# Kernel optimization log

Hardware: AMD Instinct MI355X
Metric: run time of the kernel (lower is better)

Reference implementation:

```python
"""Hybrid chunk-causal streaming-encoder block (Griffin-style gated parallel merge).

One layer: pre-RMSNorm -> single combined input projection whose columns feed
  A) differential attention (8 heads, QK-norm, partial rotary, block-causal chunk mask),
  B) multi-scale causal pooling mixer (4 channel groups, trailing windows 2/4/8/16),
  C) cross-attention into 256 memory tokens (4 heads, QK-norm),
  plus three per-channel sigmoid gate logits (one D_MODEL-wide gate per branch).
Each branch is projected to D_MODEL, gated, summed, then one output projection.
Then pre-RMSNorm -> gated MLP with causal depthwise conv (width 3) between up-projection and activation.

Inputs:  x (BATCH, SEQ, D_MODEL) float32, mem (BATCH, 256, D_MODEL) float32, weights.
Output:  (BATCH, SEQ, D_MODEL).
"""
import math
import jax, jax.numpy as jnp
from jax import lax
import numpy as np

D_MODEL = 4096
BATCH = 2
SEQ = 8192
DEPTH = 1

CHUNK = 64
Q_BLOCK = 128
EPS = 1e-6
ROPE_THETA = 500000.0

DA_HEADS = 8
DA_QK_DIM = D_MODEL // 32
DA_V_DIM = 2 * DA_QK_DIM
DA_WIDTH = DA_HEADS * DA_V_DIM
DA_QK_WIDTH = DA_HEADS * 2 * DA_QK_DIM
ROPE_DIM = DA_QK_DIM // 4

POOL_WINDOWS = (2, 4, 8, 16)
POOL_GROUPS = len(POOL_WINDOWS)
POOL_WIDTH = D_MODEL // 4
POOL_GDIM = POOL_WIDTH // POOL_GROUPS

MEM_LEN = 256
MEM_HEADS = 4
MEM_HEAD_DIM = D_MODEL // 16
MEM_WIDTH = MEM_HEADS * MEM_HEAD_DIM

N_BRANCHES = 3
IN_WIDTH = 3 * DA_QK_WIDTH + POOL_WIDTH + MEM_WIDTH + N_BRANCHES * D_MODEL

D_FF = ((8 * D_MODEL // 3 + 255) // 256) * 256
CONV_W = 3


def rmsnorm(x, g):
    xf = x.astype(jnp.float32)
    y = xf * lax.rsqrt(jnp.mean(xf * xf, axis=-1, keepdims=True) + EPS)
    return y.astype(x.dtype) * g


def rope_tables(seq):
    pos = jnp.arange(seq, dtype=jnp.float32)
    inv = ROPE_THETA ** (-jnp.arange(0, ROPE_DIM, 2, dtype=jnp.float32) / ROPE_DIM)
    ang = pos[:, None] * inv[None, :]
    return jnp.cos(ang), jnp.sin(ang)


def partial_rope(x, cos, sin):
    half = ROPE_DIM // 2
    c = cos[:, None, None, :].astype(x.dtype)
    s = sin[:, None, None, :].astype(x.dtype)
    x1 = x[..., :half]
    x2 = x[..., half:ROPE_DIM]
    rot = jnp.concatenate([x1 * c - x2 * s, x2 * c + x1 * s], axis=-1)
    return jnp.concatenate([rot, x[..., ROPE_DIM:]], axis=-1)


def diff_attention(q, k, v, lam, g_subln, lambda_init):
    b, s = q.shape[0], q.shape[1]
    nblk = s // Q_BLOCK
    scale = DA_QK_DIM ** -0.5
    key_chunk = jnp.arange(s) // CHUNK
    qb = q.reshape(b, nblk, Q_BLOCK, DA_HEADS, 2, DA_QK_DIM).transpose(1, 0, 2, 3, 4, 5)
    neg = jnp.finfo(jnp.float32).min

    def block(args):
        qblk, i = args
        q_chunk = (i * Q_BLOCK + jnp.arange(Q_BLOCK)) // CHUNK
        allowed = key_chunk[None, :] <= q_chunk[:, None]
        sc = jnp.einsum('bqhcd,bkhcd->bhcqk', qblk, k).astype(jnp.float32) * scale
        sc = jnp.where(allowed, sc, neg)
        p = jax.nn.softmax(sc, axis=-1)
        a = p[:, :, 0] - lam * p[:, :, 1]
        return jnp.einsum('bhqk,bkhd->bqhd', a.astype(v.dtype), v)

    o = lax.map(block, (qb, jnp.arange(nblk)))
    o = o.transpose(1, 0, 2, 3, 4).reshape(b, s, DA_HEADS, DA_V_DIM)
    o = rmsnorm(o, g_subln) * (1.0 - lambda_init)
    return o.reshape(b, s, DA_WIDTH)


def pool_mixer(u, w_pool, pool_scale):
    b, s = u.shape[0], u.shape[1]
    ug = u.reshape(b, s, POOL_GROUPS, POOL_GDIM)
    cs = jnp.cumsum(ug.astype(jnp.float32), axis=1)
    cs_pad = jnp.pad(cs, ((0, 0), (1, 0), (0, 0), (0, 0)))
    win = jnp.array(POOL_WINDOWS, dtype=jnp.int32)
    t = jnp.arange(s, dtype=jnp.int32)[:, None]
    lo = jnp.maximum(t + 1 - win[None, :], 0)
    gidx = jnp.arange(POOL_GROUPS)[None, :]
    lower = cs_pad[:, lo, gidx, :]
    cnt = jnp.minimum(t + 1, win[None, :]).astype(jnp.float32)
    mean = (cs_pad[:, 1:] - lower) / cnt[None, :, :, None]
    y = (mean - ug.astype(jnp.float32)).astype(u.dtype)
    y = jnp.einsum('bsgi,gio->bsgo', y, w_pool) * pool_scale
    return y.reshape(b, s, POOL_WIDTH)


def mem_attention(qm, mem, g_mem, w_mkv, g_qm, g_km):
    b, s = qm.shape[0], qm.shape[1]
    q = rmsnorm(qm.reshape(b, s, MEM_HEADS, MEM_HEAD_DIM), g_qm)
    kv = (rmsnorm(mem, g_mem) @ w_mkv).reshape(b, mem.shape[1], 2, MEM_HEADS, MEM_HEAD_DIM)
    k = rmsnorm(kv[:, :, 0], g_km)
    v = kv[:, :, 1]
    sc = jnp.einsum('bshd,bmhd->bhsm', q, k).astype(jnp.float32) * (MEM_HEAD_DIM ** -0.5)
    p = jax.nn.softmax(sc, axis=-1).astype(v.dtype)
    o = jnp.einsum('bhsm,bmhd->bshd', p, v)
    return o.reshape(b, s, MEM_WIDTH)


def conv_ffn(h, w_up, conv_w, conv_b, w_down):
    u = h @ w_up
    up = jnp.pad(u, ((0, 0), (CONV_W - 1, 0), (0, 0)))
    s = u.shape[1]
    u = up[:, 0:s] * conv_w[0] + up[:, 1:s + 1] * conv_w[1] + up[:, 2:s + 2] * conv_w[2] + conv_b
    gate, val = jnp.split(u, 2, axis=-1)
    return (jax.nn.silu(gate) * val) @ w_down


def setup_inputs(seed: int = 0) -> dict:
    key = jax.random.key(seed)
    ks = jax.random.split(key, 32)
    f32 = jnp.float32
    nrm = lambda k, shape, scale: jax.random.normal(k, shape, f32) * scale
    gain = lambda k, shape: 1.0 + 0.1 * jax.random.normal(k, shape, f32)
    L = DEPTH
    return {
        "x": nrm(ks[0], (BATCH, SEQ, D_MODEL), 1.0),
        "mem": nrm(ks[1], (BATCH, MEM_LEN, D_MODEL), 1.0),
        "g_attn_norm": gain(ks[2], (L, D_MODEL)),
        "w_in": nrm(ks[3], (L, D_MODEL, IN_WIDTH), D_MODEL ** -0.5),
        "g_qa": gain(ks[4], (L, DA_QK_DIM)),
        "g_ka": gain(ks[5], (L, DA_QK_DIM)),
        "lam_q1": nrm(ks[6], (L, DA_QK_DIM), 0.1),
        "lam_k1": nrm(ks[7], (L, DA_QK_DIM), 0.1),
        "lam_q2": nrm(ks[8], (L, DA_QK_DIM), 0.1),
        "lam_k2": nrm(ks[9], (L, DA_QK_DIM), 0.1),
        "g_subln": gain(ks[10], (L, DA_V_DIM)),
        "w_pool": nrm(ks[11], (L, POOL_GROUPS, POOL_GDIM, POOL_GDIM), POOL_GDIM ** -0.5),
        "pool_scale": gain(ks[12], (L, POOL_GROUPS, POOL_GDIM)),
        "g_mem": gain(ks[13], (L, D_MODEL)),
        "w_mkv": nrm(ks[14], (L, D_MODEL, 2 * MEM_WIDTH), D_MODEL ** -0.5),
        "g_qm": gain(ks[15], (L, MEM_HEAD_DIM)),
        "g_km": gain(ks[16], (L, MEM_HEAD_DIM)),
        "w_a": nrm(ks[17], (L, DA_WIDTH, D_MODEL), DA_WIDTH ** -0.5),
        "w_b": nrm(ks[18], (L, POOL_WIDTH, D_MODEL), POOL_WIDTH ** -0.5),
        "w_c": nrm(ks[19], (L, MEM_WIDTH, D_MODEL), MEM_WIDTH ** -0.5),
        "w_o": nrm(ks[20], (L, D_MODEL, D_MODEL), D_MODEL ** -0.5),
        "g_ffn_norm": gain(ks[21], (L, D_MODEL)),
        "w_up": nrm(ks[22], (L, D_MODEL, 2 * D_FF), D_MODEL ** -0.5),
        "conv_w": nrm(ks[23], (L, CONV_W, 2 * D_FF), CONV_W ** -0.5),
        "conv_b": nrm(ks[24], (L, 2 * D_FF), 0.01),
        "w_down": nrm(ks[25], (L, D_FF, D_MODEL), D_FF ** -0.5),
    }


def reference(x, mem, g_attn_norm, w_in, g_qa, g_ka, lam_q1, lam_k1, lam_q2, lam_k2,
              g_subln, w_pool, pool_scale, g_mem, w_mkv, g_qm, g_km, w_a, w_b, w_c,
              w_o, g_ffn_norm, w_up, conv_w, conv_b, w_down):
    b, s = x.shape[0], x.shape[1]
    cos, sin = rope_tables(s)
    splits = np.cumsum([DA_QK_WIDTH, DA_QK_WIDTH, DA_QK_WIDTH, POOL_WIDTH, MEM_WIDTH]).tolist()
    for l in range(DEPTH):
        lambda_init = 0.8 - 0.6 * math.exp(-0.3 * l)
        h = rmsnorm(x, g_attn_norm[l])
        proj = h @ w_in[l]
        qa, ka, va, up, qm, gl = jnp.split(proj, splits, axis=-1)
        qa = partial_rope(rmsnorm(qa.reshape(b, s, DA_HEADS, 2, DA_QK_DIM), g_qa[l]), cos, sin)
        ka = partial_rope(rmsnorm(ka.reshape(b, s, DA_HEADS, 2, DA_QK_DIM), g_ka[l]), cos, sin)
        va = va.reshape(b, s, DA_HEADS, DA_V_DIM)
        lam = (jnp.exp(jnp.sum(lam_q1[l].astype(jnp.float32) * lam_k1[l].astype(jnp.float32)))
               - jnp.exp(jnp.sum(lam_q2[l].astype(jnp.float32) * lam_k2[l].astype(jnp.float32)))
               + lambda_init)
        ya = diff_attention(qa, ka, va, lam, g_subln[l], lambda_init)
        yb = pool_mixer(up, w_pool[l], pool_scale[l])
        yc = mem_attention(qm, mem, g_mem[l], w_mkv[l], g_qm[l], g_km[l])
        gates = jax.nn.sigmoid(gl.reshape(b, s, N_BRANCHES, D_MODEL))
        merged = (gates[:, :, 0] * (ya @ w_a[l]) + gates[:, :, 1] * (yb @ w_b[l])
                  + gates[:, :, 2] * (yc @ w_c[l]))
        x = x + merged @ w_o[l]
        x = x + conv_ffn(rmsnorm(x, g_ffn_norm[l]), w_up[l], conv_w[l], conv_b[l], w_down[l])
    return x
```

## Files before the change

kernel.hip:

```cpp
#include <hip/hip_runtime.h>
#include <cstdio>
#include <cstdint>

#define LAS __attribute__((address_space(3)))
#define GAS __attribute__((address_space(1)))
typedef unsigned short bf16_t;
typedef short bf16x8 __attribute__((ext_vector_type(8)));
typedef short s16x4 __attribute__((ext_vector_type(4)));
typedef float f32x2 __attribute__((ext_vector_type(2)));
typedef float f32x4 __attribute__((ext_vector_type(4)));
typedef float f32x16 __attribute__((ext_vector_type(16)));
typedef unsigned u32x2 __attribute__((ext_vector_type(2)));
typedef unsigned u32x4 __attribute__((ext_vector_type(4)));
typedef __bf16 bf16x2_t __attribute__((ext_vector_type(2)));
typedef int v8i32 __attribute__((ext_vector_type(8)));

constexpr int BATCH = 2, SEQ = 8192, DMODEL = 4096, MTOK = BATCH * SEQ;
constexpr int NIN = 20480, DFF = 11008, NUP = 2 * DFF, MEMLEN = 256, MROWS = BATCH * MEMLEN;
constexpr float EPS = 1e-6f, LOG2E = 1.4426950408889634f;
constexpr float LAMBDA_INIT = 0.2f;
constexpr int NWAVES = 8;

constexpr size_t MiB = 1u << 20;
constexpr size_t WS_CTL = 0, CTL_ZERO_BYTES = 32768;
constexpr size_t WS_WUP = 2 * MiB;
constexpr size_t WS_WDOWN = 174 * MiB;
constexpr size_t WS_WIN = 260 * MiB;
constexpr size_t WS_WG8 = 324 * MiB;
constexpr size_t DO_H8 = 128 * MiB;
constexpr size_t WS_WA = 420 * MiB;
constexpr size_t WS_WB = 436 * MiB;
constexpr size_t WS_WC = 444 * MiB;
constexpr size_t WS_WO = 452 * MiB;
constexpr size_t WS_WMKV = 484 * MiB;
constexpr size_t WS_WPOOL = 500 * MiB;
constexpr size_t WS_KVM = 501 * MiB;
constexpr size_t WS_HM = 503 * MiB;
constexpr size_t WS_QA = 508 * MiB, WS_KA = 572 * MiB, WS_VA = 636 * MiB;
constexpr size_t WS_UP = 700 * MiB, WS_QM = 732 * MiB;
constexpr size_t WS_GL = 764 * MiB;
constexpr size_t WS_YP = 1148 * MiB;
constexpr size_t WS_MERGED = 508 * MiB;
constexpr size_t WS_X1B = 260 * MiB;
constexpr size_t WS_ACT = 852 * MiB;
constexpr size_t WS_SSQ = 1196 * MiB;
constexpr size_t WS_HALO = 1200 * MiB;
constexpr size_t WS_WBF = 960 * MiB;
constexpr size_t WS_WPF = 968 * MiB;
constexpr size_t WS_END = 1222 * MiB;
constexpr size_t DO_YA = 192 * MiB, DO_YB = 128 * MiB, DO_YC = 160 * MiB;
constexpr size_t WS_RS1 = 1 * MiB;

constexpr int CW_TMO = 0;
constexpr int CW_BAR = 4096;
constexpr int CW_P0A = 64;

constexpr int RING_OFF = 0, RING_BYTES = 131072;
constexpr int LDSCTL_OFF = RING_BYTES, MISC_OFF = LDSCTL_OFF + 320;
constexpr int WSF_OFF = RING_BYTES + 1024;
constexpr int XCH_OFF = RING_BYTES + 4096;
constexpr int RSTD_OFF = RING_BYTES + 12288;
constexpr int LDS_BYTES = 155648;

__device__ __forceinline__ float bflo(unsigned w) { return __uint_as_float(w << 16); }
__device__ __forceinline__ float bfhi(unsigned w) { return __uint_as_float(w & 0xffff0000u); }
__device__ __forceinline__ unsigned pk2(float lo, float hi) { f32x2 v = {lo, hi}; bf16x2_t b = __builtin_convertvector(v, bf16x2_t); return __builtin_bit_cast(unsigned, b); }
__device__ __forceinline__ float sigmoidf_fast(float a) { return __builtin_amdgcn_rcpf(1.0f + __builtin_amdgcn_exp2f(-LOG2E * a)); }
template <int K> __device__ __forceinline__ float sx(float v) { return __int_as_float(__builtin_amdgcn_ds_swizzle(__float_as_int(v), (K << 10) | 0x1f)); }
__device__ __forceinline__ float sum32x(float v) { auto rr = __builtin_amdgcn_permlane32_swap(__float_as_uint(v), __float_as_uint(v), false, false); return __uint_as_float(rr[0]) + __uint_as_float(rr[1]); }
__device__ __forceinline__ float max32x(float v) { auto rr = __builtin_amdgcn_permlane32_swap(__float_as_uint(v), __float_as_uint(v), false, false); return fmaxf(__uint_as_float(rr[0]), __uint_as_float(rr[1])); }
__device__ __forceinline__ float wave_sum(float v) { v += sx<1>(v); v += sx<2>(v); v += sx<4>(v); v += sx<8>(v); v += sx<16>(v); return sum32x(v); }
__device__ __forceinline__ float wave_max(float v) { v = fmaxf(v, sx<1>(v)); v = fmaxf(v, sx<2>(v)); v = fmaxf(v, sx<4>(v)); v = fmaxf(v, sx<8>(v)); v = fmaxf(v, sx<16>(v)); return max32x(v); }
__device__ __forceinline__ void unpack8(const u32x4 w, float (&f)[8]) { f[0] = bflo(w.x); f[1] = bfhi(w.x); f[2] = bflo(w.y); f[3] = bfhi(w.y); f[4] = bflo(w.z); f[5] = bfhi(w.z); f[6] = bflo(w.w); f[7] = bfhi(w.w); }
__device__ __forceinline__ unsigned pk4_fp8(float a, float b, float c, float d) { int p = __builtin_amdgcn_cvt_pk_fp8_f32(a, b, 0, false); p = __builtin_amdgcn_cvt_pk_fp8_f32(c, d, p, true); return (unsigned)p; }
__device__ __forceinline__ void gate_unpack8(const u32x2 w, float (&f)[8]) { f[0] = (float)(w.x & 0xffu); f[1] = (float)((w.x >> 8) & 0xffu); f[2] = (float)((w.x >> 16) & 0xffu); f[3] = (float)(w.x >> 24);
                                                                            f[4] = (float)(w.y & 0xffu); f[5] = (float)((w.y >> 8) & 0xffu); f[6] = (float)((w.y >> 16) & 0xffu); f[7] = (float)(w.y >> 24); }
#define LDS_WAIT() asm volatile("s_waitcnt lgkmcnt(0)" ::: "memory")
#define VM_WAIT() asm volatile("s_waitcnt vmcnt(0)" ::: "memory")

namespace pg8 {
constexpr int BM = 256, BK = 64, HALF = 128, HTB = HALF * BK * 2, STAGE_BYTES = 8 * HTB, NXCD = 8, WGM = 8;
__host__ __device__ __forceinline__ int lds_byte(int r, int c) { const int st = (r >> 4) * 2 + (c >> 5), rr = r & 15, cc = c & 31, ob = rr * 64 + cc * 2; return st * 1024 + (ob ^ (((ob >> 9) & 1) << 5)); }
__host__ __device__ __forceinline__ void stage_rc(int b, int& R, int& C) { const int st = b / 1024, sb = b % 1024, swz = sb ^ (((sb >> 9) & 1) << 5); R = (st >> 1) * 16 + swz / 64; C = (st & 1) * 32 + (swz % 64) / 2; }
// ... 321 lines not shown
                const f32x4 w1z = (fr == 0) ? w1 : (f32x4){0.f, 0.f, 0.f, 0.f}, w0z = (fr < 2) ? w0 : (f32x4){0.f, 0.f, 0.f, 0.f};
#pragma unroll
                for (int ai = 0; ai < 2; ++ai) {
                    const bool has = (wr == 1) || (ai == 1);
                    const int pai = (wr == 1) ? ai : 0, pwr = (wr == 1) ? 0 : 1;
                    f32x4 P = (f32x4){0.f, 0.f, 0.f, 0.f};
                    if (has && fr >= 14) P = xch[((((pai * 2 + pwr) * 4 + wc) * 2 + (fr - 14)) * 4 + fq) * 4 + bj * 2 + n];
#pragma unroll
                    for (int m = 3; m >= 0; --m) {
                        const f32x4 cur = acc[ai][bj][m][n]; const f32x4 prv = (m > 0) ? acc[ai][bj][m - 1][n] : P; f32x4 y;
#pragma unroll
                        for (int e = 0; e < 4; ++e) {
                            float t = w2[e] * cur[e] + bb[e];
                            asm("v_fmac_f32_dpp %0, %1, %2 row_shr:1 row_mask:0xf bank_mask:0xf bound_ctrl:1" : "+v"(t) : "v"(cur[e]), "v"(w1[e]));
                            asm("v_fmac_f32_dpp %0, %1, %2 row_shr:2 row_mask:0xf bank_mask:0xf bound_ctrl:1" : "+v"(t) : "v"(cur[e]), "v"(w0[e]));
                            asm("v_fmac_f32_dpp %0, %1, %2 row_ror:1 row_mask:0xf bank_mask:0xf" : "+v"(t) : "v"(prv[e]), "v"(w1z[e]));
                            asm("v_fmac_f32_dpp %0, %1, %2 row_ror:2 row_mask:0xf bank_mask:0xf" : "+v"(t) : "v"(prv[e]), "v"(w0z[e]));
                            y[e] = t; }
                        acc[ai][bj][m][n] = y; } }
                asm volatile("" ::: "memory");
#pragma unroll
                for (int ai = 0; ai < 2; ++ai)
#pragma unroll
                    for (int m = 0; m < 4; ++m) asm volatile("" : "+v"(acc[ai][bj][m][n]));
            }
#undef CW_LOAD
        const int row0 = u.pm * BM + wr * 64 + fr;
#pragma unroll
        for (int ai = 0; ai < 2; ++ai)
#pragma unroll
            for (int m = 0; m < 4; ++m) { f32x4 y0, y1;
#pragma unroll
                for (int e = 0; e < 4; ++e) { const float g0 = acc[ai][0][m][0][e], g1 = acc[ai][0][m][1][e];
                    y0[e] = g0 * sigmoidf_fast(g0) * acc[ai][1][m][0][e]; y1[e] = g1 * sigmoidf_fast(g1) * acc[ai][1][m][1][e]; }
                u32x4 w; w.x = pk2(y0[0], y0[1]); w.y = pk2(y0[2], y0[3]); w.z = pk2(y1[0], y1[1]); w.w = pk2(y1[2], y1[3]);
                *(u32x4*)(act + (size_t)(row0 + ai * HALF + m * 16) * DFF + ch) = w; }
    }
};

struct Seg { const char* A; const char* B; int lda, ldb, nt; };
struct Gemm1 {
    static constexpr int NSEG = 1; static constexpr bool FP8 = false, UNIFORM = true;
    const bf16_t* A; const bf16_t* Bt; int lda, ldb, K, a_pn_off;
    __device__ __forceinline__ Seg seg(const Unit& u, int) const { Seg s; s.A = (const char*)(A + (size_t)u.pm * BM * lda + (size_t)u.pn * a_pn_off); s.B = (const char*)(Bt + (size_t)u.pn * BM * ldb); s.lda = lda; s.ldb = ldb; s.nt = K / BK; return s; }
};
struct Gemm8 {
    static constexpr int NSEG = 1; static constexpr bool FP8 = true, UNIFORM = true;
    const unsigned char* A; const unsigned char* Bt; int kbytes;
    __device__ __forceinline__ Seg seg(const Unit& u, int) const { Seg s; s.A = (const char*)(A + (size_t)u.pm * BM * kbytes); s.B = (const char*)(Bt + (size_t)u.pn * BM * kbytes); s.lda = kbytes / 2; s.ldb = kbytes / 2; s.nt = kbytes / 128; return s; }
};
struct Gemm3 {
    static constexpr int NSEG = 3; static constexpr bool FP8 = false, UNIFORM = false;
    const bf16_t* A[3]; const bf16_t* Bt[3]; int K[3];
    __device__ __forceinline__ Seg seg(const Unit& u, int i) const { const bf16_t* a = i == 0 ? A[0] : (i == 1 ? A[1] : A[2]); const bf16_t* b = i == 0 ? Bt[0] : (i == 1 ? Bt[1] : Bt[2]); const int k = i == 0 ? K[0] : (i == 1 ? K[1] : K[2]);
        Seg s; s.A = (const char*)(a + (size_t)u.pm * BM * k); s.B = (const char*)(b + (size_t)u.pn * BM * k); s.lda = k; s.ldb = k; s.nt = k / BK; return s; }
};

template <class Epi, class Sched, class GemmT>
__device__ __forceinline__ void gemm_phase(LAS unsigned char* lds, const GemmT& g, const Sched& S, const Epi& E, const int wid) {
    int lane = (int)__builtin_amdgcn_mbcnt_hi(~0u, __builtin_amdgcn_mbcnt_lo(~0u, 0u)); asm volatile("" : "+v"(lane));
    const int tid = wid * 64 + lane, wr = wid >> 2, wc = wid & 3, fr = lane & 15, fq = lane >> 4;
    constexpr int NSEG = GemmT::NSEG;
    int RA[2], RB[2], CC[2];
#pragma unroll
    for (int i = 0; i < 2; ++i) { int R, C; stage_rc2(tid * 16 + i * 8192, R, C); RA[i] = R; RB[i] = Epi::PERM ? ((R & ~31) + perm32(R & 31)) : R; CC[i] = C; }
    const size_t kstep = (size_t)(BK * 2);
    const unsigned ldsw = (unsigned)wid * 1024u;
// ... 375 lines not shown
        }
    }
    __syncthreads();
}

__device__ __forceinline__ void transpose_item(const float* W, int N, int k0, int nsrc0, bf16_t* WT, int ldt, int ndst0, LAS float* scr, int lane, const float* kscale = nullptr) {
    float wv[32];
#pragma unroll
    for (int i = 0; i < 32; ++i) wv[i] = __builtin_nontemporal_load(&W[(size_t)(k0 + 2 * i + (lane >> 5)) * N + nsrc0 + (lane & 31)]);
#pragma unroll
    for (int i = 0; i < 32; ++i) { const int kk = 2 * i + (lane >> 5); const float sc = kscale ? kscale[k0 + kk] : 1.0f; scr[kk * 33 + (lane & 31)] = wv[i] * sc; }
    LDS_WAIT(); asm volatile("" ::: "memory");
    const int c = lane & 7;
#pragma unroll
    for (int j = 0; j < 4; ++j) { const int n = (lane >> 3) + 8 * j; const LAS float* s = scr + (8 * c) * 33 + n;
        u32x4 o; o.x = pk2(s[0 * 33], s[1 * 33]); o.y = pk2(s[2 * 33], s[3 * 33]); o.z = pk2(s[4 * 33], s[5 * 33]); o.w = pk2(s[6 * 33], s[7 * 33]);
        *(GAS u32x4*)(WT + (size_t)(ndst0 + n) * ldt + k0 + 8 * c) = o; }
    LDS_WAIT(); asm volatile("" ::: "memory");
}
__device__ __forceinline__ void transpose_item_fp8(const float* W, int N, int k0, int nsrc0, unsigned char* WT8, int ldt, int ndst0, LAS float* scr, int lane, float scale) {
    float wv[32];
#pragma unroll
    for (int i = 0; i < 32; ++i) wv[i] = __builtin_nontemporal_load(&W[(size_t)(k0 + 2 * i + (lane >> 5)) * N + nsrc0 + (lane & 31)]);
#pragma unroll
    for (int i = 0; i < 32; ++i) { const int kk = 2 * i + (lane >> 5); scr[kk * 33 + (lane & 31)] = wv[i] * scale; }
    LDS_WAIT(); asm volatile("" ::: "memory");
    const int c = lane & 7;
#pragma unroll
    for (int j = 0; j < 4; ++j) { const int n = (lane >> 3) + 8 * j; const LAS float* s = scr + (8 * c) * 33 + n;
        u32x2 o; o.x = pk4_fp8(s[0 * 33], s[1 * 33], s[2 * 33], s[3 * 33]); o.y = pk4_fp8(s[4 * 33], s[5 * 33], s[6 * 33], s[7 * 33]);
        *(GAS u32x2*)(WT8 + (size_t)(ndst0 + n) * ldt + k0 + 8 * c) = o; }
    LDS_WAIT(); asm volatile("" ::: "memory");
}
__device__ __forceinline__ void ti_load(float (&wv)[32], const float* W, int N, int k0, int nsrc0, int lane) {
#pragma unroll
    for (int i = 0; i < 32; ++i) wv[i] = __builtin_nontemporal_load(&W[(size_t)(k0 + 2 * i + (lane >> 5)) * N + nsrc0 + (lane & 31)]);
}
__device__ __forceinline__ void ti_finish(const float (&wv)[32], int k0, bf16_t* WT, int ldt, int ndst0, LAS float* scr, int lane, const float* kscale) {
#pragma unroll
    for (int i = 0; i < 32; ++i) { const int kk = 2 * i + (lane >> 5); scr[kk * 33 + (lane & 31)] = wv[i] * kscale[k0 + kk]; }
    LDS_WAIT(); asm volatile("" ::: "memory");
    const int c = lane & 7;
#pragma unroll
    for (int j = 0; j < 4; ++j) { const int n = (lane >> 3) + 8 * j; const LAS float* sp = scr + (8 * c) * 33 + n;
        u32x4 o; o.x = pk2(sp[0 * 33], sp[1 * 33]); o.y = pk2(sp[2 * 33], sp[3 * 33]); o.z = pk2(sp[4 * 33], sp[5 * 33]); o.w = pk2(sp[6 * 33], sp[7 * 33]);
        *(GAS u32x4*)(WT + (size_t)(ndst0 + n) * ldt + k0 + 8 * c) = o; }
    LDS_WAIT(); asm volatile("" ::: "memory");
}
__constant__ unsigned char QB_TAB[15][5] = {
    {59, 34, 33, 5, 3}, {58, 38, 32, 4, 2}, {61, 35, 31, 6, 1}, {60, 37, 30, 7, 0}, {63, 36, 29, 8, 255}, {62, 39, 26, 9, 255}, {57, 40, 28, 10, 255}, {56, 41, 27, 11, 255},
    {55, 42, 25, 12, 255}, {54, 43, 24, 13, 255}, {53, 44, 23, 14, 255}, {52, 45, 22, 15, 255}, {51, 46, 21, 16, 255}, {50, 47, 20, 17, 255}, {49, 48, 19, 18, 255}};

__device__ __forceinline__ void tr_plain(const float* W, int K, int N, bf16_t* WT, LAS float* scr, int r, int lane) {
    const int nblk = N / 32, kb = r / nblk, nb = r % nblk;
    transpose_item(W, N, 64 * kb, 32 * nb, WT, K, 32 * nb, scr, lane);
}
__device__ __forceinline__ void rms_row_4096(const float* xrow, const float* g, bf16_t* orow, int lane, unsigned char* qrow = nullptr, float* rs_out = nullptr) {
    const GAS f32x4* xr = (const GAS f32x4*)xrow + lane; const GAS f32x4* gr = (const GAS f32x4*)g + lane;
    f32x4 v[16]; float s = 0.f;
#pragma unroll
    for (int j = 0; j < 16; ++j) { v[j] = __builtin_nontemporal_load(xr + 64 * j); s += (v[j].x * v[j].x + v[j].y * v[j].y) + (v[j].z * v[j].z + v[j].w * v[j].w); }
    const float rstd = 1.f / sqrtf(wave_sum(s) * (1.f / 4096.f) + EPS);
    if (rs_out != nullptr && lane == 0) *rs_out = rstd;
    GAS u32x2* o8 = (GAS u32x2*)orow + lane;
#pragma unroll
    for (int j = 0; j < 16; ++j) { const f32x4 gg = gr[64 * j]; const float y0 = v[j].x * rstd * gg.x, y1 = v[j].y * rstd * gg.y, y2 = v[j].z * rstd * gg.z, y3 = v[j].w * rstd * gg.w;
        u32x2 w; if (rs_out != nullptr) { w.x = pk2(v[j].x, v[j].y); w.y = pk2(v[j].z, v[j].w); } else { w.x = pk2(y0, y1); w.y = pk2(y2, y3); }
        o8[64 * j] = w;
        if (qrow) ((GAS unsigned*)qrow + lane)[64 * j] = pk4_fp8(y0, y1, y2, y3); }
}
__constant__ float ROPE_INV2PI[16] = {1.5915494309e-01f, 7.0086521588e-02f, 3.0863763405e-02f, 1.3591370636e-02f, 5.9851857127e-03f, 2.6356758987e-03f, 1.1606636412e-03f, 5.1111750454e-04f,
                                      2.2507907904e-04f, 9.9117309369e-05f, 4.3647952793e-05f, 1.9221100685e-05f, 8.4643308082e-06f, 3.7274086019e-06f, 1.6414262628e-06f, 7.2282930688e-07f};
template <int W>
__device__ __forceinline__ void pool_prep_seg(const bf16_t* src, bf16_t* dst, int t0) {
    u32x4 wv[W - 1 + 16];
#pragma unroll
    for (int k = 0; k < W - 1 + 16; ++k) { const int rel = k - (W - 1); wv[k] = (rel >= 0 || t0 > 0) ? *(const u32x4*)(src + (ptrdiff_t)rel * 1024) : (u32x4){0u, 0u, 0u, 0u}; }
    float sm[8];
#pragma unroll
    for (int e = 0; e < 8; ++e) sm[e] = 0.f;
#pragma unroll
    for (int k = 0; k < W - 1; ++k) { float f[8]; unpack8(wv[k], f);
#pragma unroll
        for (int e = 0; e < 8; ++e) sm[e] += f[e]; }
#pragma unroll
// ... 56 lines not shown
        if (xb_leader(wave)) { __builtin_amdgcn_fence(__ATOMIC_RELEASE, "agent"); asm volatile("s_waitcnt vmcnt(0)" ::: "memory"); (void)xb_add(ctl + CW_P0A, 1u); }
    } else xcd_barrier(bar, wave);
    if (vcu < MKV_CUS && p0_split) {
        if (xb_leader(wave)) { XB_SPIN(xb_ld(ctl + CW_P0A) != (unsigned)G, ctl + CW_BAR); __builtin_amdgcn_fence(__ATOMIC_ACQUIRE, "agent"); asm volatile("s_waitcnt vmcnt(0)" ::: "memory"); }
        __syncthreads();
        struct OneUnit { int id; __device__ __forceinline__ bool next(int i, pg8::Unit& u) const { if (i != 0) return false; u.pm = id >> 3; u.pn = id & 7; return true; } };
        pg8::Gemm1 g{HM, W_MKV, DMODEL, DMODEL, DMODEL, 0}; OneUnit S{vcu};
        pg8::EpiKvm E{KVM, g_km, (LAS float*)(lds + XCH_OFF)};
        pg8::gemm_phase<pg8::EpiKvm, OneUnit, pg8::Gemm1>(lds + RING_OFF, g, S, E, wave);
        {
            PHASE_IDS();
            LAS float* scr = (LAS float*)(lds + RING_OFF + wave * 16384);
            for (int it = wave; it < 128; it += NWAVES) { const int kb = it >> 3, nb = it & 7;
                transpose_item(w_b, 4096, 64 * kb, 256 * vcu + 32 * nb, W_B, 1024, 256 * vcu + 32 * nb, scr, lane, pool_scale); }
            bf16_t* WPc = (bf16_t*)(ws + WS_WPF) + (size_t)vcu * (1024 * 256);
#pragma unroll 1
            for (int r0 = wave * 128; r0 < wave * 128 + 128; r0 += 16) { f32x4 v[16];
#pragma unroll
                for (int j = 0; j < 16; ++j) v[j] = __builtin_nontemporal_load((const f32x4*)(w_pool + (size_t)(r0 + j) * 256 + 4 * lane));
#pragma unroll
                for (int j = 0; j < 16; ++j) { u32x2 w; w.x = pk2(v[j][0], v[j][1]); w.y = pk2(v[j][2], v[j][3]); *(u32x2*)(WPc + (size_t)(r0 + j) * 256 + 4 * lane) = w; } }
            asm volatile("s_waitcnt vmcnt(0)" ::: "memory");
            __syncthreads();
            if (xb_leader(wave)) { __builtin_amdgcn_fence(__ATOMIC_ACQ_REL, "agent"); asm volatile("s_waitcnt vmcnt(0)" ::: "memory"); }
            __syncthreads();
            struct FoldUnits { int pm; __device__ __forceinline__ bool next(int i, pg8::Unit& u) const { if (i >= 4) return false; u.pm = pm; u.pn = i; return true; } };
            pg8::Gemm1 gf{W_B, WPc, 1024, 256, 256, 256}; FoldUnits Sf{vcu};
            pg8::EpiBf16 Ef{(bf16_t*)(ws + WS_WBF), 1024, nullptr};
            pg8::gemm_phase<pg8::EpiBf16, FoldUnits, pg8::Gemm1>(lds + RING_OFF, gf, Sf, Ef, wave);
        }
    } else {
        PHASE_IDS();
        const bool split = p0_split;
        const bool defer_wup = (G == 256);
        const bool defer_wdown = (G == 256);
        const int gwb = split ? (vcu - MKV_CUS) * NWAVES + wave : gw, NGWB = split ? (G - MKV_CUS) * NWAVES : NGW;
        LAS float* scr = (LAS float*)(lds + RING_OFF + wave * 16384);
        constexpr int I_IN = 64 * 640, I_A = 32 * 128, I_B = 0, I_C = 16 * 128, I_O = 64 * 128, I_UP = 64 * 688, I_DN = 172 * 128, I_PL = 0;
        constexpr int NITEMS = I_IN + I_A + I_B + I_C + I_O + I_UP + I_DN + I_PL;
        for (int it = gwb; it < NITEMS; it += NGWB) {
            int r = it;
            if (r < I_IN) { const int kb = r / 640, nb = r % 640;
                if (nb < 224) transpose_item(w_in, NIN, 64 * kb, 32 * nb, W_IN, 4096, 32 * nb, scr, lane, g_attn);
                else transpose_item_fp8(w_in, NIN, 64 * kb, 32 * nb, WG8, 4096, 32 * nb - 7168, scr, lane, 64.0f);
                continue; }
            r -= I_IN;
            if (r < I_A) { tr_plain(w_a, 2048, 4096, W_A, scr, r, lane); continue; }
            r -= I_A;
            if (r < I_B) { continue; }
            r -= I_B;
            if (r < I_C) { tr_plain(w_c, 1024, 4096, W_C, scr, r, lane); continue; }
            r -= I_C;
            if (r < I_O) { tr_plain(w_o, 4096, 4096, W_O, scr, r, lane); continue; }
            r -= I_O;
            if (r < I_UP) {
                const int kb = r / 688, nb = r % 688, nd = 32 * nb, tile = nd >> 8, j = nd & 255;
                const int nsrc = (j < 128) ? tile * 128 + j : DFF + tile * 128 + (j - 128);
                if (!defer_wup) transpose_item(w_up, NUP, 64 * kb, nsrc, W_UP, 4096, nd, scr, lane, g_ffn);
                continue; }
            r -= I_UP;
            if (r < I_DN) { if (!defer_wdown) tr_plain(w_down, DFF, 4096, W_DOWN, scr, r, lane); continue; }
            r -= I_DN;
            (void)r;
        }
        for (int m = gwb; m < MTOK; m += NGWB) rms_row_4096(x + (size_t)m * DMODEL, g_attn, XB + (size_t)m * DMODEL, lane, H8 + (size_t)m * DMODEL, RS1 + m);
    }
    xcd_barrier(bar, wave);

    {
        pg8::Gemm8 g{H8, WG8, DMODEL}; pg8::StaticOrder S; S.init(MTOK, 13312, G, bx);
        pg8::EpiG8 E{GL, QM, g_qm, (LAS float*)(lds + XCH_OFF)};
        pg8::gemm_phase<pg8::EpiG8, pg8::StaticOrder, pg8::Gemm8>(lds + RING_OFF, g, S, E, wave);
    }
    {
        pg8::Gemm1 g{XB, W_IN, DMODEL, DMODEL, DMODEL, 0}; pg8::StaticOrder S; S.init(MTOK, 7168, G, bx);
        pg8::Unit u0; int pm_base = 0;
        if (S.next(0, u0)) pm_base = u0.pm & ~7;
        { PHASE_IDS();
          LAS float* tab = (LAS float*)(lds + RSTD_OFF);
#pragma unroll
          for (int k = 0; k < 4; ++k) tab[tid + 512 * k] = RS1[pm_base * 256 + tid + 512 * k];
          asm volatile("s_waitcnt lgkmcnt(0)\n\ts_barrier" ::: "memory"); }
        pg8::EpiProj E{QA, UPB, QM, nullptr, (const LAS float*)(lds + RSTD_OFF), pm_base, g_qa, g_ka, g_qm, (LAS float*)(lds + XCH_OFF), ROPE_INV2PI};
        pg8::gemm_phase<pg8::EpiProj, pg8::StaticOrder, pg8::Gemm1>(lds + RING_OFF, g, S, E, wave);
    }
    xcd_barrier(bar, wave);

    {
        PHASE_IDS();
        {
            pg8::StaticOrder S; S.init(MTOK, 1024, G, bx); pg8::Unit pu;
            for (int i = 0; S.next(i, pu); ++i) {
                const int gq = pu.pn, row0 = pu.pm * 256 + (tid >> 5) * 16, c = gq * 32 + (tid & 31);
                const bf16_t* src = UPB + (size_t)row0 * 1024 + c * 8; bf16_t* dst = YP + (size_t)row0 * 1024 + c * 8; const int t0 = row0 & (SEQ - 1);
                if (gq == 0) pool_prep_seg<2>(src, dst, t0); else if (gq == 1) pool_prep_seg<4>(src, dst, t0); else if (gq == 2) pool_prep_seg<8>(src, dst, t0); else pool_prep_seg<16>(src, dst, t0);
            }
        }
        float lam, negb_a;
        {
            const float a1 = lam_q1[lane] * lam_k1[lane] + lam_q1[lane + 64] * lam_k1[lane + 64];
            const float a2 = lam_q2[lane] * lam_k2[lane] + lam_q2[lane + 64] * lam_k2[lane + 64];
            lam = expf(wave_sum(a1)) - expf(wave_sum(a2)) + LAMBDA_INIT;
            const float gq = wave_max(fmaxf(fabsf(g_qa[lane]), fabsf(g_qa[lane + 64]))), gk = wave_max(fmaxf(fabsf(g_ka[lane]), fabsf(g_ka[lane + 64])));
            negb_a = -(11.313708498984761f * LOG2E * 1.02f) * gq * gk;
            lam = __uint_as_float(__builtin_amdgcn_readfirstlane(__float_as_uint(lam))); negb_a = __uint_as_float(__builtin_amdgcn_readfirstlane(__float_as_uint(negb_a)));
        }
        LAS float* wsf = (LAS float*)(lds + WSF_OFF) + wave * 64;
        if (G == 256 && (vcu & 31) >= 30) {
            PHASE_IDS();
            LAS float* scr = (LAS float*)(lds + RING_OFF + wave * 16384);
            constexpr int I_UPC = 64 * 688, NCW = 16 * NWAVES;
            const int cw = ((vcu >> 5) * 2 + (vcu & 31) - 30) * NWAVES + wave;
#define WUP_ARGS(it_) const int kb_ = (it_) / 688, nb_ = (it_) % 688, nd_ = 32 * nb_, tile_ = nd_ >> 8, j_ = nd_ & 255; const int nsrc_ = (j_ < 128) ? tile_ * 128 + j_ : DFF + tile_ * 128 + (j_ - 128)
            float wa[32], wb[32];
            { WUP_ARGS(cw); ti_load(wa, w_up, NUP, 64 * kb_, nsrc_, lane); }
#pragma unroll 1
            for (int it = cw; it < I_UPC; it += 2 * NCW) {
                const int it2 = it + NCW, it3 = it + 2 * NCW;
                if (it2 < I_UPC) { WUP_ARGS(it2); ti_load(wb, w_up, NUP, 64 * kb_, nsrc_, lane); }
                { WUP_ARGS(it); (void)nsrc_; ti_finish(wa, 64 * kb_, W_UP, 4096, nd_, scr, lane, g_ffn); }
                if (it3 < I_UPC) { WUP_ARGS(it3); ti_load(wa, w_up, NUP, 64 * kb_, nsrc_, lane); }
                if (it2 < I_UPC) { WUP_ARGS(it2); (void)nsrc_; ti_finish(wb, 64 * kb_, W_UP, 4096, nd_, scr, lane, g_ffn); }
            }
#undef WUP_ARGS
            asm volatile("s_waitcnt vmcnt(0) lgkmcnt(0)\n\ts_barrier" ::: "memory");
        }
        if (G == 256 && (vcu & 31) < 30) {
            const int xj = vcu & 31, bh = (vcu >> 5) * 2 + xj / 15, slot = xj % 15, b = bh >> 3, h = bh & 7;
            const int comp = wave >> 2, qg = (wave & 3) ^ (comp << 1);
#pragma unroll 1
            for (int ui = 0; ui < 5; ++ui) {
                const int qb = QB_TAB[slot][ui];
                if (qb == 255) break;
                const size_t rowbase = (size_t)b * SEQ; const int q0 = qb * 128 + qg * 32;
                f32x4 O[16][2]; float lq[2];
                att::attn_core16(O, lq, QA + (rowbase + q0) * 2048 + h * 256 + comp * 128, 2048, KA + rowbase * 2048 + h * 256, VA + rowbase * 2048 + h * 256, 2048,
                                 2 * qb + 2, 2 * qb + 1 + (qg >> 1), comp * 16, negb_a, lds + RING_OFF, wave);
                int ln = (int)__builtin_amdgcn_mbcnt_hi(~0u, __builtin_amdgcn_mbcnt_lo(~0u, 0u)); asm volatile("" : "+v"(ln));
                const int fr = ln & 15, fq = ln >> 4;
                LAS f32x4* stage = (LAS f32x4*)(lds + RING_OFF + qg * 32768) + ln;
                const float f0 = ((comp == 1) ? lam : 1.0f) * __builtin_amdgcn_rcpf(lq[0]), f1 = ((comp == 1) ? lam : 1.0f) * __builtin_amdgcn_rcpf(lq[1]);
#define DA_FIN(MINE) do { \
                    _Pragma("unroll") for (int db = 0; db < 16; ++db) stage[((1 - (MINE)) * 16 + db) * 64] = O[db][1 - (MINE)] * ((MINE) ? f0 : f1); \
                    asm volatile("s_waitcnt lgkmcnt(0)\n\ts_barrier" ::: "memory"); \
                    const float fm_ = (MINE) ? f1 : f0; float ss = 0.f; \
                    _Pragma("unroll") for (int db = 0; db < 16; ++db) { const f32x4 a_ = O[db][MINE] * fm_, b_ = stage[((MINE) * 16 + db) * 64]; const f32x4 v = (MINE) ? (b_ - a_) : (a_ - b_); O[db][MINE] = v; \
                        ss += (v[0] * v[0] + v[1] * v[1]) + (v[2] * v[2] + v[3] * v[3]); } \
                    ss += sx<16>(ss); ss = sum32x(ss); \
                    const float rn = (1.0f - LAMBDA_INIT) * __builtin_amdgcn_rsqf(ss * (1.f / 256.f) + EPS); \
                    const float* gp = g_subln + 4 * fq; asm volatile("" : "+v"(gp)); \
                    LAS unsigned char* rb_ = lds + RING_OFF + qg * 32768 + (MINE) * 16384;        \
                    _Pragma("unroll") for (int db = 0; db < 16; ++db) { const f32x4 g4 = *(const f32x4*)(gp + 16 * db); const f32x4 v = O[db][MINE] * rn * g4; \
                        u32x2 w; w.x = pk2(v[0], v[1]); w.y = pk2(v[2], v[3]); att::rowbuf_put(rb_, fr, fq, 0, db, w); } \
                    att::rowbuf_store<16>(rb_, ln, YA + (rowbase + q0 + (MINE) * 16) * 2048 + h * 256, 2048); } while (0)
                if (comp == 0) DA_FIN(0); else DA_FIN(1);
#undef DA_FIN
                asm volatile("s_waitcnt lgkmcnt(0)\n\ts_barrier" ::: "memory");
            }
        }
        if (G == 256) {
            PHASE_IDS();
            LAS float* wsf = (LAS float*)(lds + WSF_OFF) + wave * 64;
            const int bhm = vcu >> 5, qb = vcu & 31, b = bhm >> 2, hm = bhm & 3;
            const size_t rowbase = (size_t)b * SEQ; const int q0 = qb * 256 + wave * 32;
            float negb_m;
            { float m1 = 0.f, m2 = 0.f;
// ... 11 lines not shown
        pg8::StaticOrder S; S.init(MTOK, DMODEL, G, bx);
        pg8::Gemm3 g{{YA, YP, YC}, {W_A, (const bf16_t*)(ws + WS_WBF), W_C}, {2048, 1024, 1024}};
        pg8::EpiMerge E{MERGED, GL};
        pg8::gemm_phase<pg8::EpiMerge, pg8::StaticOrder, pg8::Gemm3>(lds + RING_OFF, g, S, E, wave);
    }
    xcd_barrier(bar, wave);

    {
        pg8::Gemm1 g{MERGED, W_O, DMODEL, DMODEL, DMODEL, 0}; pg8::StaticOrder S; S.init(MTOK, DMODEL, G, bx);
        pg8::EpiX1 E{XB, X1B, SSQ};
        pg8::gemm_phase<pg8::EpiX1, pg8::StaticOrder, pg8::Gemm1>(lds + RING_OFF, g, S, E, wave);
    }
    xcd_barrier(bar, wave);

    {
        pg8::Gemm1 g{X1B, W_UP, DMODEL, DMODEL, DMODEL, 0}; pg8::StaticOrder S; S.init(MTOK, NUP, G, bx);
        pg8::Unit u0; int pm_base = 0;
        if (S.next(0, u0)) pm_base = u0.pm & ~7;
        {
            PHASE_IDS();
            LAS float* tab = (LAS float*)(lds + RSTD_OFF);
#pragma unroll 1
            for (int k = 0; k < 4; k += 2) {
                const int lr0 = tid + 512 * k, lr1 = lr0 + 512; const float* p0 = SSQ + (size_t)(pm_base * 256 + lr0) * 64; const float* p1 = p0 + (size_t)512 * 64;
                f32x4 v0[16], v1[16];
#pragma unroll
                for (int j = 0; j < 16; ++j) { v0[j] = *(const f32x4*)(p0 + 4 * j); v1[j] = *(const f32x4*)(p1 + 4 * j); }
                float q0 = 0.f, q1 = 0.f;
#pragma unroll
                for (int j = 0; j < 16; ++j) { q0 += (v0[j][0] + v0[j][1]) + (v0[j][2] + v0[j][3]); q1 += (v1[j][0] + v1[j][1]) + (v1[j][2] + v1[j][3]); }
                tab[lr0] = 1.0f / sqrtf(q0 * (1.f / 4096.f) + EPS); tab[lr1] = 1.0f / sqrtf(q1 * (1.f / 4096.f) + EPS); }
            asm volatile("s_waitcnt lgkmcnt(0)\n\ts_barrier" ::: "memory");
        }
        pg8::EpiUpConv E{ACT, conv_w, conv_b, HALO, (LAS f32x4*)(lds + XCH_OFF), (const LAS float*)(lds + RSTD_OFF), pm_base};
        pg8::gemm_phase<pg8::EpiUpConv, pg8::StaticOrder, pg8::Gemm1>(lds + RING_OFF, g, S, E, wave);
        pg8::Unit ux;
        if (G == 256 && !S.next(21, ux)) {
            PHASE_IDS();
            LAS float* scr = (LAS float*)(lds + RING_OFF + wave * 16384);
            const int gwi = (bx - 128) * NWAVES + wave;
            if (bx >= 128) for (int it = gwi; it < 172 * 128; it += 128 * NWAVES) tr_plain(w_down, DFF, 4096, W_DOWN, scr, it, lane);
        }
    }
    xcd_barrier(bar, wave);
    {
        PHASE_IDS();
        const int gt = vcu * (NWAVES * 64) + tid, NGT = G * NWAVES * 64;
        for (int idx = gt; idx < 64 * (DFF / 4); idx += NGT) {
            const int pm = idx / (DFF / 4), ch = (idx - pm * (DFF / 4)) * 4;
            if ((pm & 31) == 0) continue;
            f32x4 yy[2][2];
#pragma unroll
            for (int bj = 0; bj < 2; ++bj) { const int col = bj * DFF + ch;
                const f32x4 um2 = *(const f32x4*)(HALO + (size_t)((pm - 1) * 4 + 2) * NUP + col), um1 = *(const f32x4*)(HALO + (size_t)((pm - 1) * 4 + 3) * NUP + col);
                const f32x4 u0v = *(const f32x4*)(HALO + (size_t)(pm * 4 + 0) * NUP + col), u1v = *(const f32x4*)(HALO + (size_t)(pm * 4 + 1) * NUP + col);
                const f32x4 w0 = *(const f32x4*)(conv_w + col), w1 = *(const f32x4*)(conv_w + NUP + col), w2 = *(const f32x4*)(conv_w + 2 * NUP + col), bb = *(const f32x4*)(conv_b + col);
                yy[bj][0] = w2 * u0v + w1 * um1 + w0 * um2 + bb; yy[bj][1] = w2 * u1v + w1 * u0v + w0 * um1 + bb; }
#pragma unroll
            for (int r = 0; r < 2; ++r) { f32x4 y;
#pragma unroll
                for (int e = 0; e < 4; ++e) { const float gv = yy[0][r][e]; y[e] = gv * sigmoidf_fast(gv) * yy[1][r][e]; }
                u32x2 w; w.x = pk2(y[0], y[1]); w.y = pk2(y[2], y[3]); *(u32x2*)(ACT + (size_t)(pm * 256 + r) * DFF + ch) = w; }
        }
    }
    xcd_barrier(bar, wave);

    {
// ... 28 lines not shown
```

Before: 7.118 ms.

## Move W_up transpose back to prologue, simplify attention scheduling, prescale conv weights

The W_up weight transpose no longer runs on two dedicated CUs per XCD during the attention phase; it now runs in the prologue alongside the other weight transposes. Every CU now takes a simple four-block zigzag of query blocks instead of following a 15-slot lookup table. The conv weights and bias are also prescaled by -log2e (gate half) and -1/log2e (up half) into a workspace buffer, which drops one multiply per element inside the sigmoid of the fused up-projection epilogue. The trade-off is a longer prologue in exchange for more CUs doing attention and a balanced causal workload.

```diff
diff --git a/kernel.hip b/kernel.hip
--- a/kernel.hip
+++ b/kernel.hip
@@ -49,6 +49,7 @@
 constexpr size_t WS_WPF = 968 * MiB;
 constexpr size_t WS_END = 1222 * MiB;
 constexpr size_t DO_YA = 192 * MiB, DO_YB = 128 * MiB, DO_YC = 160 * MiB;
+constexpr size_t WS_CWS = 1 * MiB + 256 * 1024;
 constexpr size_t WS_RS1 = 1 * MiB;
 
 constexpr int CW_TMO = 0;
@@ -436,7 +437,7 @@
             for (int m = 0; m < 4; ++m) { f32x4 y0, y1;
 #pragma unroll
                 for (int e = 0; e < 4; ++e) { const float g0 = acc[ai][0][m][0][e], g1 = acc[ai][0][m][1][e];
-                    y0[e] = g0 * sigmoidf_fast(g0) * acc[ai][1][m][0][e]; y1[e] = g1 * sigmoidf_fast(g1) * acc[ai][1][m][1][e]; }
+                    y0[e] = g0 * __builtin_amdgcn_rcpf(1.0f + __builtin_amdgcn_exp2f(g0)) * acc[ai][1][m][0][e]; y1[e] = g1 * __builtin_amdgcn_rcpf(1.0f + __builtin_amdgcn_exp2f(g1)) * acc[ai][1][m][1][e]; }
                 u32x4 w; w.x = pk2(y0[0], y0[1]); w.y = pk2(y0[2], y0[3]); w.z = pk2(y1[0], y1[1]); w.w = pk2(y1[2], y1[3]);
                 *(u32x4*)(act + (size_t)(row0 + ai * HALF + m * 16) * DFF + ch) = w; }
     }
@@ -878,25 +879,6 @@
         *(GAS u32x2*)(WT8 + (size_t)(ndst0 + n) * ldt + k0 + 8 * c) = o; }
     LDS_WAIT(); asm volatile("" ::: "memory");
 }
-__device__ __forceinline__ void ti_load(float (&wv)[32], const float* W, int N, int k0, int nsrc0, int lane) {
-#pragma unroll
-    for (int i = 0; i < 32; ++i) wv[i] = __builtin_nontemporal_load(&W[(size_t)(k0 + 2 * i + (lane >> 5)) * N + nsrc0 + (lane & 31)]);
-}
-__device__ __forceinline__ void ti_finish(const float (&wv)[32], int k0, bf16_t* WT, int ldt, int ndst0, LAS float* scr, int lane, const float* kscale) {
-#pragma unroll
-    for (int i = 0; i < 32; ++i) { const int kk = 2 * i + (lane >> 5); scr[kk * 33 + (lane & 31)] = wv[i] * kscale[k0 + kk]; }
-    LDS_WAIT(); asm volatile("" ::: "memory");
-    const int c = lane & 7;
-#pragma unroll
-    for (int j = 0; j < 4; ++j) { const int n = (lane >> 3) + 8 * j; const LAS float* sp = scr + (8 * c) * 33 + n;
-        u32x4 o; o.x = pk2(sp[0 * 33], sp[1 * 33]); o.y = pk2(sp[2 * 33], sp[3 * 33]); o.z = pk2(sp[4 * 33], sp[5 * 33]); o.w = pk2(sp[6 * 33], sp[7 * 33]);
-        *(GAS u32x4*)(WT + (size_t)(ndst0 + n) * ldt + k0 + 8 * c) = o; }
-    LDS_WAIT(); asm volatile("" ::: "memory");
-}
-__constant__ unsigned char QB_TAB[15][5] = {
-    {59, 34, 33, 5, 3}, {58, 38, 32, 4, 2}, {61, 35, 31, 6, 1}, {60, 37, 30, 7, 0}, {63, 36, 29, 8, 255}, {62, 39, 26, 9, 255}, {57, 40, 28, 10, 255}, {56, 41, 27, 11, 255},
-    {55, 42, 25, 12, 255}, {54, 43, 24, 13, 255}, {53, 44, 23, 14, 255}, {52, 45, 22, 15, 255}, {51, 46, 21, 16, 255}, {50, 47, 20, 17, 255}, {49, 48, 19, 18, 255}};
-
 __device__ __forceinline__ void tr_plain(const float* W, int K, int N, bf16_t* WT, LAS float* scr, int r, int lane) {
     const int nblk = N / 32, kb = r / nblk, nb = r % nblk;
     transpose_item(W, N, 64 * kb, 32 * nb, WT, K, 32 * nb, scr, lane);
@@ -1019,7 +1001,6 @@
     } else {
         PHASE_IDS();
         const bool split = p0_split;
-        const bool defer_wup = (G == 256);
         const bool defer_wdown = (G == 256);
         const int gwb = split ? (vcu - MKV_CUS) * NWAVES + wave : gw, NGWB = split ? (G - MKV_CUS) * NWAVES : NGW;
         LAS float* scr = (LAS float*)(lds + RING_OFF + wave * 16384);
@@ -1043,13 +1024,15 @@
             if (r < I_UP) {
                 const int kb = r / 688, nb = r % 688, nd = 32 * nb, tile = nd >> 8, j = nd & 255;
                 const int nsrc = (j < 128) ? tile * 128 + j : DFF + tile * 128 + (j - 128);
-                if (!defer_wup) transpose_item(w_up, NUP, 64 * kb, nsrc, W_UP, 4096, nd, scr, lane, g_ffn);
-                continue; }
+                transpose_item(w_up, NUP, 64 * kb, nsrc, W_UP, 4096, nd, scr, lane, g_ffn); continue; }
             r -= I_UP;
             if (r < I_DN) { if (!defer_wdown) tr_plain(w_down, DFF, 4096, W_DOWN, scr, r, lane); continue; }
             r -= I_DN;
             (void)r;
         }
+        { float* cws = (float*)(ws + WS_CWS);
+          for (int i = gwb * 64 + lane; i < 4 * NUP; i += NGWB * 64) { const int k = i / NUP, c = i - k * NUP; const float sc = (c < DFF) ? -LOG2E : -(1.0f / LOG2E);
+              cws[i] = ((k < 3) ? conv_w[(size_t)k * NUP + c] : conv_b[c]) * sc; } }
         for (int m = gwb; m < MTOK; m += NGWB) rms_row_4096(x + (size_t)m * DMODEL, g_attn, XB + (size_t)m * DMODEL, lane, H8 + (size_t)m * DMODEL, RS1 + m);
     }
     xcd_barrier(bar, wave);
@@ -1093,32 +1076,12 @@
             lam = __uint_as_float(__builtin_amdgcn_readfirstlane(__float_as_uint(lam))); negb_a = __uint_as_float(__builtin_amdgcn_readfirstlane(__float_as_uint(negb_a)));
         }
         LAS float* wsf = (LAS float*)(lds + WSF_OFF) + wave * 64;
-        if (G == 256 && (vcu & 31) >= 30) {
-            PHASE_IDS();
-            LAS float* scr = (LAS float*)(lds + RING_OFF + wave * 16384);
-            constexpr int I_UPC = 64 * 688, NCW = 16 * NWAVES;
-            const int cw = ((vcu >> 5) * 2 + (vcu & 31) - 30) * NWAVES + wave;
-#define WUP_ARGS(it_) const int kb_ = (it_) / 688, nb_ = (it_) % 688, nd_ = 32 * nb_, tile_ = nd_ >> 8, j_ = nd_ & 255; const int nsrc_ = (j_ < 128) ? tile_ * 128 + j_ : DFF + tile_ * 128 + (j_ - 128)
-            float wa[32], wb[32];
-            { WUP_ARGS(cw); ti_load(wa, w_up, NUP, 64 * kb_, nsrc_, lane); }
-#pragma unroll 1
-            for (int it = cw; it < I_UPC; it += 2 * NCW) {
-                const int it2 = it + NCW, it3 = it + 2 * NCW;
-                if (it2 < I_UPC) { WUP_ARGS(it2); ti_load(wb, w_up, NUP, 64 * kb_, nsrc_, lane); }
-                { WUP_ARGS(it); (void)nsrc_; ti_finish(wa, 64 * kb_, W_UP, 4096, nd_, scr, lane, g_ffn); }
-                if (it3 < I_UPC) { WUP_ARGS(it3); ti_load(wa, w_up, NUP, 64 * kb_, nsrc_, lane); }
-                if (it2 < I_UPC) { WUP_ARGS(it2); (void)nsrc_; ti_finish(wb, 64 * kb_, W_UP, 4096, nd_, scr, lane, g_ffn); }
-            }
-#undef WUP_ARGS
-            asm volatile("s_waitcnt vmcnt(0) lgkmcnt(0)\n\ts_barrier" ::: "memory");
-        }
-        if (G == 256 && (vcu & 31) < 30) {
-            const int xj = vcu & 31, bh = (vcu >> 5) * 2 + xj / 15, slot = xj % 15, b = bh >> 3, h = bh & 7;
+        if (G == 256) {
+            const int bh = vcu >> 4, s = vcu & 15, b = bh >> 3, h = bh & 7;
             const int comp = wave >> 2, qg = (wave & 3) ^ (comp << 1);
 #pragma unroll 1
-            for (int ui = 0; ui < 5; ++ui) {
-                const int qb = QB_TAB[slot][ui];
-                if (qb == 255) break;
+            for (int ui = 0; ui < 4; ++ui) {
+                const int qb = (ui == 0) ? s : (ui == 1) ? 31 - s : (ui == 2) ? 32 + s : 63 - s;
                 const size_t rowbase = (size_t)b * SEQ; const int q0 = qb * 128 + qg * 32;
                 f32x4 O[16][2]; float lq[2];
                 att::attn_core16(O, lq, QA + (rowbase + q0) * 2048 + h * 256 + comp * 128, 2048, KA + rowbase * 2048 + h * 256, VA + rowbase * 2048 + h * 256, 2048,
@@ -1196,7 +1159,7 @@
                 tab[lr0] = 1.0f / sqrtf(q0 * (1.f / 4096.f) + EPS); tab[lr1] = 1.0f / sqrtf(q1 * (1.f / 4096.f) + EPS); }
             asm volatile("s_waitcnt lgkmcnt(0)\n\ts_barrier" ::: "memory");
         }
-        pg8::EpiUpConv E{ACT, conv_w, conv_b, HALO, (LAS f32x4*)(lds + XCH_OFF), (const LAS float*)(lds + RSTD_OFF), pm_base};
+        pg8::EpiUpConv E{ACT, (const float*)(ws + WS_CWS), (const float*)(ws + WS_CWS) + 3 * NUP, HALO, (LAS f32x4*)(lds + XCH_OFF), (const LAS float*)(lds + RSTD_OFF), pm_base};
         pg8::gemm_phase<pg8::EpiUpConv, pg8::StaticOrder, pg8::Gemm1>(lds + RING_OFF, g, S, E, wave);
         pg8::Unit ux;
         if (G == 256 && !S.next(21, ux)) {
```

Result: no change. 7.025 ms (-1.3%).
